# Kernel tuning notes

Hardware: AMD Instinct MI355X
Metric: run time of the kernel (lower is better)

The kernel has to match this reference:

```python
import jax, jax.numpy as jnp
from jax import lax

D_MODEL = 1024
BATCH = 2
SEQ = 16384
DEPTH = 2

CONV_DIM = 512
CONV_WIDTH = 3
NSA_HEADS = 8
NSA_GROUPS = 2
HEADS_PER_GROUP = NSA_HEADS // NSA_GROUPS
HEAD_DIM = 64
ROT_DIM = HEAD_DIM // 4
ROPE_THETA = 500000.0
CMP_BLOCK = 32
CMP_STRIDE = 16
CMP_HIDDEN = 256
SLC_BLOCK = 64
N_SELECT = 16
WINDOW = 512
MEM_LEN = 256
MEM_HEADS = 4
MEM_HEAD_DIM = 128
D_FF = 2816
Q_BLOCK = 128
EPS = 1e-6
NEG = -1e30
BIG = 1e30
SPLIT_SIZES = (CONV_DIM, CONV_DIM, CONV_DIM, NSA_HEADS * HEAD_DIM, 6 * NSA_GROUPS * HEAD_DIM, 3 * NSA_HEADS, MEM_HEADS * MEM_HEAD_DIM, 3 * D_MODEL)
MIX_IN = 3 * CONV_DIM + NSA_HEADS * HEAD_DIM + 6 * NSA_GROUPS * HEAD_DIM + 3 * NSA_HEADS + MEM_HEADS * MEM_HEAD_DIM + 3 * D_MODEL


def rms_norm(x, g):
    xf = x.astype(jnp.float32)
    y = xf * lax.rsqrt(jnp.mean(xf * xf, axis=-1, keepdims=True) + EPS)
    return (y * g.astype(jnp.float32)).astype(x.dtype)


def swiglu(h, w_in, w_out):
    a, b = jnp.split(h @ w_in, 2, axis=-1)
    return (jax.nn.silu(a) * b) @ w_out


def rope_tables(positions):
    inv_freq = ROPE_THETA ** (-jnp.arange(0, ROT_DIM, 2, dtype=jnp.float32) / ROT_DIM)
    ang = positions.astype(jnp.float32)[..., None] * inv_freq
    return jnp.cos(ang)[:, :, None, :], jnp.sin(ang)[:, :, None, :]


def partial_rope(t, cos, sin):
    half = ROT_DIM // 2
    t1, t2, rest = t[..., :half], t[..., half:ROT_DIM], t[..., ROT_DIM:]
    return jnp.concatenate([t1 * cos - t2 * sin, t2 * cos + t1 * sin, rest], axis=-1)


def masked_softmax(s, mask):
    s = jnp.where(mask, s.astype(jnp.float32), NEG)
    m = jnp.max(s, axis=-1, keepdims=True)
    p = jnp.where(mask, jnp.exp(s - m), 0.0)
    return p / jnp.maximum(jnp.sum(p, axis=-1, keepdims=True), 1e-30)


def short_conv(v, w):
    return lax.conv_general_dilated(v, w[:, None, :].astype(v.dtype), window_strides=(1,),
                                    padding=[(CONV_WIDTH - 1, 0)],
                                    dimension_numbers=('NWC', 'WIO', 'NWC'),
                                    feature_group_count=v.shape[-1])


def compress(t, pos_emb, w1, b1, w2):
    b, s, g, d = t.shape
    chunks = t.reshape(b, s // CMP_STRIDE, CMP_STRIDE, g, d)
    blocks = jnp.concatenate([chunks[:, :-1], chunks[:, 1:]], axis=2)
    blocks = blocks + pos_emb[None, None, :, None, :]
    flat = jnp.moveaxis(blocks, 3, 2).reshape(b, -1, g, CMP_BLOCK * d)
    return jax.nn.gelu(flat @ w1 + b1) @ w2


def cmp_to_slc_matrix(n_cmp, n_slc):
    i = jnp.arange(n_cmp)[:, None] * CMP_STRIDE
    j = jnp.arange(n_slc)[None, :] * SLC_BLOCK
    ov = jnp.minimum(i + CMP_BLOCK, j + SLC_BLOCK) - jnp.maximum(i, j)
    return jnp.maximum(ov, 0).astype(jnp.float32) / CMP_BLOCK


def nsa_attention(q, q_rot, k_cmp, v_cmp, k_slc, v_slc, k_win, v_win, gates):
    b, s, h, d = q.shape
    n_cmp = k_cmp.shape[1]
    n_slc = s // SLC_BLOCK
    top = min(N_SELECT, n_slc)
    scale = HEAD_DIM ** -0.5
    q_plain_g = q.reshape(b, s, NSA_GROUPS, HEADS_PER_GROUP, d)
    q_rot_g = q_rot.reshape(b, s, NSA_GROUPS, HEADS_PER_GROUP, d)
    kc = jnp.transpose(k_cmp, (0, 2, 1, 3))
    vc = jnp.transpose(v_cmp, (0, 2, 1, 3))
    cmp_end = jnp.arange(n_cmp) * CMP_STRIDE + CMP_BLOCK - 1
    overlap = cmp_to_slc_matrix(n_cmp, n_slc)
    ks_blocks = k_slc.reshape(b, n_slc, SLC_BLOCK, NSA_GROUPS, d).transpose(0, 3, 1, 2, 4)
    vs_blocks = v_slc.reshape(b, n_slc, SLC_BLOCK, NSA_GROUPS, d).transpose(0, 3, 1, 2, 4)
    pad = ((0, 0), (WINDOW, 0), (0, 0), (0, 0))
    kw_pad = jnp.pad(k_win, pad)
    vw_pad = jnp.pad(v_win, pad)
    bi = jnp.arange(b)[:, None, None, None]
    gi = jnp.arange(NSA_GROUPS)[None, :, None, None]
    blk = jnp.arange(n_slc)

    def block(start):
        t = start + jnp.arange(Q_BLOCK)
        qp = lax.dynamic_slice_in_dim(q_plain_g, start, Q_BLOCK, axis=1)
        qr = lax.dynamic_slice_in_dim(q_rot_g, start, Q_BLOCK, axis=1)
        s_c = jnp.einsum('bqghd,bgnd->bghqn', qp, kc) * scale
        p_c = masked_softmax(s_c, cmp_end[None, :] <= t[:, None])
        o_c = jnp.einsum('bghqn,bgnd->bqghd', p_c.astype(vc.dtype), vc)
        imp = jnp.einsum('bghqn,nj->bgqj', p_c, overlap)
        cur = (t // SLC_BLOCK)[:, None]
        forced = (blk == 0) | (blk == cur) | (blk == cur - 1)
        imp = jnp.where(blk > cur, NEG, jnp.where(forced, BIG, imp))
        _, idx = lax.top_k(imp, top)
        ks = ks_blocks[bi, gi, idx].reshape(b, NSA_GROUPS, Q_BLOCK, top * SLC_BLOCK, d)
        vs = vs_blocks[bi, gi, idx].reshape(b, NSA_GROUPS, Q_BLOCK, top * SLC_BLOCK, d)
        kpos = (idx[..., None] * SLC_BLOCK + jnp.arange(SLC_BLOCK)).reshape(b, NSA_GROUPS, Q_BLOCK, top * SLC_BLOCK)
        m_s = kpos <= t[None, None, :, None]
        s_s = jnp.einsum('bqghd,bgqld->bghql', qr, ks) * scale
        p_s = masked_softmax(s_s, m_s[:, :, None])
        o_s = jnp.einsum('bghql,bgqld->bqghd', p_s.astype(vs.dtype), vs)
        kw = lax.dynamic_slice_in_dim(kw_pad, start, WINDOW + Q_BLOCK, axis=1)
        vw = lax.dynamic_slice_in_dim(vw_pad, start, WINDOW + Q_BLOCK, axis=1)
        wpos = start - WINDOW + jnp.arange(WINDOW + Q_BLOCK)
        m_w = (wpos[None, :] >= 0) & (wpos[None, :] <= t[:, None]) & (wpos[None, :] > t[:, None] - WINDOW)
        s_w = jnp.einsum('bqghd,bkgd->bghqk', qr, kw) * scale
        p_w = masked_softmax(s_w, m_w)
        o_w = jnp.einsum('bghqk,bkgd->bqghd', p_w.astype(vw.dtype), vw)
        g = lax.dynamic_slice_in_dim(gates, start, Q_BLOCK, axis=1)
        return g[..., 0:1] * o_c + g[..., 1:2] * o_s + g[..., 2:3] * o_w

    out = lax.map(block, jnp.arange(s // Q_BLOCK) * Q_BLOCK)
    return jnp.moveaxis(out, 0, 1).reshape(b, s, h * d)


def token_mixer(h, mem, cos, sin, mem_g, w_in, conv_w, cmp_pos_k, cmp_pos_v,
                ck_w1, ck_b1, ck_w2, cv_w1, cv_b1, cv_w2,
                w_mem_kv, w_br_conv, w_br_nsa, w_br_mem, w_out):
    b, s, _ = h.shape
    points, acc = [], 0
    for n in SPLIT_SIZES[:-1]:
        acc += n
        points.append(acc)
    u, bg, cg, q, kv, nsa_g, q_mem, merge_g = jnp.split(h @ w_in, points, axis=-1)
    cos = cos.astype(h.dtype)
    sin = sin.astype(h.dtype)
    y_conv = bg * short_conv(cg * u, conv_w)
    q = q.reshape(b, s, NSA_HEADS, HEAD_DIM)
    kv = kv.reshape(b, s, 6, NSA_GROUPS, HEAD_DIM)
    k_cmp = compress(kv[:, :, 0], cmp_pos_k, ck_w1, ck_b1, ck_w2)
    v_cmp = compress(kv[:, :, 1], cmp_pos_v, cv_w1, cv_b1, cv_w2)
    k_slc = partial_rope(kv[:, :, 2], cos, sin)
    k_win = partial_rope(kv[:, :, 4], cos, sin)
    q_rot = partial_rope(q, cos, sin)
    gates = jax.nn.sigmoid(nsa_g).reshape(b, s, NSA_GROUPS, HEADS_PER_GROUP, 3)
    y_nsa = nsa_attention(q, q_rot, k_cmp, v_cmp, k_slc, kv[:, :, 3], k_win, kv[:, :, 5], gates)
    m_len = mem.shape[1]
    mkv = (rms_norm(mem, mem_g) @ w_mem_kv).reshape(b, m_len, 2, MEM_HEADS, MEM_HEAD_DIM)
    q_m = q_mem.reshape(b, s, MEM_HEADS, MEM_HEAD_DIM)
    s_m = jnp.einsum('bshd,bmhd->bhsm', q_m, mkv[:, :, 0]).astype(jnp.float32) * (MEM_HEAD_DIM ** -0.5)
    p_m = jax.nn.softmax(s_m, axis=-1)
    y_mem = jnp.einsum('bhsm,bmhd->bshd', p_m.astype(mkv.dtype), mkv[:, :, 1]).reshape(b, s, MEM_HEADS * MEM_HEAD_DIM)
    g_conv, g_nsa, g_mem = jnp.split(jax.nn.sigmoid(merge_g), 3, axis=-1)
    merged = g_conv * (y_conv @ w_br_conv) + g_nsa * (y_nsa @ w_br_nsa) + g_mem * (y_mem @ w_br_mem)
    return merged @ w_out


def setup_inputs(seed: int = 0) -> dict:
    key = jax.random.key(seed)
    keys = iter(jax.random.split(key, 40))
    L = DEPTH

    def dense(shape, fan_in):
        return jax.random.normal(next(keys), shape, jnp.float32) * fan_in ** -0.5

    def gain(shape):
        return 1.0 + 0.05 * jax.random.normal(next(keys), shape, jnp.float32)

    def small(shape, scale):
        return scale * jax.random.normal(next(keys), shape, jnp.float32)

    x = jax.random.normal(next(keys), (BATCH, SEQ, D_MODEL), jnp.float32)
    mem = jax.random.normal(next(keys), (BATCH, MEM_LEN, D_MODEL), jnp.float32)
    offset = jax.random.randint(next(keys), (BATCH, 1), 0, 4096, dtype=jnp.int32)
    positions = (jnp.arange(SEQ, dtype=jnp.int32)[None, :] + offset).astype(jnp.int32)
    return {
        'x': x,
        'mem': mem,
        'positions': positions,
        'ffn1_norm_pre': gain((L, D_MODEL)),
        'ffn1_norm_post': gain((L, D_MODEL)),
        'ffn1_w_in': dense((L, D_MODEL, 2 * D_FF), D_MODEL),
        'ffn1_w_out': dense((L, D_FF, D_MODEL), D_FF),
        'mix_norm_pre': gain((L, D_MODEL)),
        'mix_norm_post': gain((L, D_MODEL)),
        'mem_norm': gain((L, D_MODEL)),
        'w_mix_in': dense((L, D_MODEL, MIX_IN), D_MODEL),
        'conv_w': dense((L, CONV_WIDTH, CONV_DIM), CONV_WIDTH),
        'cmp_pos_k': small((L, CMP_BLOCK, HEAD_DIM), 0.1),
        'cmp_pos_v': small((L, CMP_BLOCK, HEAD_DIM), 0.1),
        'cmp_k_w1': dense((L, CMP_BLOCK * HEAD_DIM, CMP_HIDDEN), CMP_BLOCK * HEAD_DIM),
        'cmp_k_b1': small((L, CMP_HIDDEN), 0.01),
        'cmp_k_w2': dense((L, CMP_HIDDEN, HEAD_DIM), CMP_HIDDEN),
        'cmp_v_w1': dense((L, CMP_BLOCK * HEAD_DIM, CMP_HIDDEN), CMP_BLOCK * HEAD_DIM),
        'cmp_v_b1': small((L, CMP_HIDDEN), 0.01),
        'cmp_v_w2': dense((L, CMP_HIDDEN, HEAD_DIM), CMP_HIDDEN),
        'w_mem_kv': dense((L, D_MODEL, 2 * MEM_HEADS * MEM_HEAD_DIM), D_MODEL),
        'w_branch_conv': dense((L, CONV_DIM, D_MODEL), CONV_DIM),
        'w_branch_nsa': dense((L, NSA_HEADS * HEAD_DIM, D_MODEL), NSA_HEADS * HEAD_DIM),
        'w_branch_mem': dense((L, MEM_HEADS * MEM_HEAD_DIM, D_MODEL), MEM_HEADS * MEM_HEAD_DIM),
        'w_mix_out': dense((L, D_MODEL, D_MODEL), D_MODEL),
        'ffn2_norm_pre': gain((L, D_MODEL)),
        'ffn2_norm_post': gain((L, D_MODEL)),
        'ffn2_w_in': dense((L, D_MODEL, 2 * D_FF), D_MODEL),
        'ffn2_w_out': dense((L, D_FF, D_MODEL), D_FF),
    }


def reference(x, mem, positions, ffn1_norm_pre, ffn1_norm_post, ffn1_w_in, ffn1_w_out,
              mix_norm_pre, mix_norm_post, mem_norm, w_mix_in, conv_w,
              cmp_pos_k, cmp_pos_v, cmp_k_w1, cmp_k_b1, cmp_k_w2, cmp_v_w1, cmp_v_b1, cmp_v_w2,
              w_mem_kv, w_branch_conv, w_branch_nsa, w_branch_mem, w_mix_out,
              ffn2_norm_pre, ffn2_norm_post, ffn2_w_in, ffn2_w_out):
    cos, sin = rope_tables(positions)
    for l in range(DEPTH):
# ... rest of the reference not shown
```

## Files before the change

kernel.hip:

```cpp
#include <hip/hip_runtime.h>
#include <hip/hip_cooperative_groups.h>
#include <cstdio>
#include <cstdint>
namespace cg = cooperative_groups;

#define LAS __attribute__((address_space(3)))
typedef unsigned short bf16_t;
typedef short bf16x8 __attribute__((ext_vector_type(8)));
typedef float f32x4 __attribute__((ext_vector_type(4)));
typedef float f32x16 __attribute__((ext_vector_type(16)));
typedef unsigned u32x4 __attribute__((ext_vector_type(4)));
typedef unsigned u32x2 __attribute__((ext_vector_type(2)));

constexpr int NBATCH = 2, S_ = 16384, T_ = NBATCH * S_, DM = 1024, FF = 2816, PP = 3584, GP = 3072, YP = 1536;
constexpr int NWAVES = 8;
constexpr float EPS = 1e-6f;
constexpr int PC_Q = 1536, PC_KV = 2048, PC_QM = 2816, PC_NG = 3328;

constexpr size_t MiB = 1u << 20;
constexpr size_t WS_W1IN = 0, WS_W1OUT = 11 * MiB, WS_WMIX = WS_W1OUT + 11 * MiB / 2, WS_WG = WS_WMIX + 7 * MiB, WS_WBR = WS_WG + 6 * MiB, WS_WOUT = WS_WBR + 3 * MiB,
                 WS_W2IN = WS_WOUT + 2 * MiB, WS_W2OUT = WS_W2IN + 11 * MiB, WS_WC1 = WS_W2OUT + 11 * MiB / 2  , WS_WMKV = WS_WC1 + 2 * MiB,
                 WS_MEMN = WS_WMKV + 2 * MiB, WS_MKV = WS_MEMN + 1 * MiB, WS_CB = WS_MKV + 1 * MiB  , WS_CBP = WS_CB + 8192  , WS_BAR = WS_CB + 8192 + 131072  ;
static_assert(WS_CB == 57 * MiB, "ws map");
constexpr size_t WS_ROPE = 58 * MiB, WS_MEMK = 60 * MiB, WS_MEMV = WS_MEMK + MiB / 2, WS_KCMP = 61 * MiB, WS_VCMP = WS_KCMP + MiB / 2, WS_CMPH = 62 * MiB,
// ... 343 lines not shown
    const int e = C.gw * 64 + C.lane;
    if (e < 512) { const int kv = e >> 8, n = e & 255; const float* pp = (const float*)(C.ws + WS_CBP) + (size_t)l * 64 * 256 + (size_t)kv * 32 * 256 + n;
        float s = (kv ? INF(18, l, 256) : INF(15, l, 256))[n];
        for (int ch = 0; ch < 32; ++ch) s += pp[ch * 256];
        ((float*)(C.ws + WS_CB))[l * 512 + e] = s; }
}
__device__ __forceinline__ void memkv_ops(const Ctx& C, int w0, int nw) {
    const bf16_t* src = (const bf16_t*)(C.ws + WS_MKV); bf16_t* ko = (bf16_t*)(C.ws + WS_MEMK); bf16_t* vo = (bf16_t*)(C.ws + WS_MEMV);
    for (int e = w0 * 64 + C.lane; e < 512 * 1024; e += nw * 64) {
        const int mr = e >> 10, col = e & 1023, kv = col >> 9, hm = (col >> 7) & 3, d = col & 127, b = mr >> 8, m = mr & 255;
        const bf16_t v = src[e];
        if (kv == 0) ko[((size_t)((((b * 4 + hm) * 8 + (m >> 5)) * 8 + (d >> 4)) * 64 + pi32(m & 31) + 32 * ((d >> 3) & 1))) * 8 + (d & 7)] = v;
        else vo[((size_t)((((b * 4 + hm) * 16 + (m >> 4)) * 4 + (d >> 5)) * 64 + (d & 31) + 32 * ((m >> 3) & 1))) * 8 + (m & 7)] = v;
    }
}

__device__ __forceinline__ void prep_items(const Ctx& C, int l, int w0, int nw) {
    const bf16_t* P = (const bf16_t*)(C.ws + WS_R1); bf16_t* Y = (bf16_t*)(C.ws + WS_Y);
    const int lane = C.lane;
    {
        const float* cw = INF(11, l, 3 * 512);
        float w[3][8];
#pragma unroll
        for (int k = 0; k < 3; ++k)
#pragma unroll
            for (int e = 0; e < 8; ++e) w[k][e] = cw[k * 512 + lane * 8 + e];
        for (int it = w0; it < T_ / 8; it += nw) {
            const int tok0 = it * 8, s0 = tok0 & (S_ - 1);
            float c1[8], c2[8];
#pragma unroll
            for (int e = 0; e < 8; ++e) { c1[e] = 0.f; c2[e] = 0.f; }
            if (s0 > 0) {
#pragma unroll
                for (int back = 2; back >= 1; --back) {
                    const bf16_t* row = P + (size_t)(tok0 - back) * PP + lane * 8;
                    const u32x4 u = *(const u32x4*)row, cc = *(const u32x4*)(row + 1024);
                    float t[8] = {bf_lo(u.x) * bf_lo(cc.x), bf_hi(u.x) * bf_hi(cc.x), bf_lo(u.y) * bf_lo(cc.y), bf_hi(u.y) * bf_hi(cc.y), bf_lo(u.z) * bf_lo(cc.z), bf_hi(u.z) * bf_hi(cc.z), bf_lo(u.w) * bf_lo(cc.w), bf_hi(u.w) * bf_hi(cc.w)};
#pragma unroll
                    for (int e = 0; e < 8; ++e) { if (back == 2) c2[e] = t[e]; else c1[e] = t[e]; }
                }
            }
#pragma unroll
            for (int tt = 0; tt < 8; ++tt) {
                const bf16_t* row = P + (size_t)(tok0 + tt) * PP + lane * 8;
                const u32x4 u = *(const u32x4*)row, bb = *(const u32x4*)(row + 512), cc = *(const u32x4*)(row + 1024);
                const float c0[8] = {bf_lo(u.x) * bf_lo(cc.x), bf_hi(u.x) * bf_hi(cc.x), bf_lo(u.y) * bf_lo(cc.y), bf_hi(u.y) * bf_hi(cc.y), bf_lo(u.z) * bf_lo(cc.z), bf_hi(u.z) * bf_hi(cc.z), bf_lo(u.w) * bf_lo(cc.w), bf_hi(u.w) * bf_hi(cc.w)};
                const float bv[8] = {bf_lo(bb.x), bf_hi(bb.x), bf_lo(bb.y), bf_hi(bb.y), bf_lo(bb.z), bf_hi(bb.z), bf_lo(bb.w), bf_hi(bb.w)};
                float o[8];
#pragma unroll
                for (int e = 0; e < 8; ++e) { o[e] = bv[e] * (w[0][e] * c2[e] + w[1][e] * c1[e] + w[2][e] * c0[e]); c2[e] = c1[e]; c1[e] = c0[e]; }
                u32x4 ov; ov.x = cvt_pk_bf16(o[0], o[1]); ov.y = cvt_pk_bf16(o[2], o[3]); ov.z = cvt_pk_bf16(o[4], o[5]); ov.w = cvt_pk_bf16(o[6], o[7]);
                *(u32x4*)(Y + (size_t)(tok0 + tt) * YP + lane * 8) = ov;
            }
        }
    }
    {
        const float* rope = (const float*)(C.ws + WS_ROPE);
        LAS bf16_t* vt = (LAS bf16_t*)(C.lds + C.wave * 4608);
        const int hi = lane >> 5, dl = lane & 31;
        for (int it = w0; it < 4 * 512; it += nw) {
            const int bg = it >> 9, tile = it & 511, b = bg >> 1, g = bg & 1;
            const size_t tokb = (size_t)b * S_ + 32 * tile;
#pragma unroll
            for (int which = 0; which < 2; ++which) {
                const int kc = PC_KV + (2 + 2 * which) * 128 + g * 64, vc = kc + 128;
                bf16_t* kop = (bf16_t*)(C.ws + (which ? WS_KWIN : WS_KSLC)); bf16_t* vop = (bf16_t*)(C.ws + (which ? WS_VWIN : WS_VSLC));
#pragma unroll
                for (int q = 0; q < 4; ++q) {
                    const int r = (lane >> 3) + 8 * q, c = lane & 7;
                    const bf16_t* row = P + (tokb + r) * PP;
                    u32x4 kv = *(const u32x4*)(row + kc + 8 * c);
                    if (c < 2) {
                        const u32x4 pv = *(const u32x4*)(row + kc + 8 * (c ^ 1));
                        const float* rt = rope + (tokb + r) * 16;
                        const f32x4 ca = *(const f32x4*)rt, cb2 = *(const f32x4*)(rt + 4), sa = *(const f32x4*)(rt + 8), sb = *(const f32x4*)(rt + 12);
                        const float cs[8] = {ca.x, ca.y, ca.z, ca.w, cb2.x, cb2.y, cb2.z, cb2.w}, sn[8] = {sa.x, sa.y, sa.z, sa.w, sb.x, sb.y, sb.z, sb.w};
                        const float mv[8] = {bf_lo(kv.x), bf_hi(kv.x), bf_lo(kv.y), bf_hi(kv.y), bf_lo(kv.z), bf_hi(kv.z), bf_lo(kv.w), bf_hi(kv.w)};
                        const float pp[8] = {bf_lo(pv.x), bf_hi(pv.x), bf_lo(pv.y), bf_hi(pv.y), bf_lo(pv.z), bf_hi(pv.z), bf_lo(pv.w), bf_hi(pv.w)};
                        const float sg = (c == 0) ? -1.f : 1.f; float o[8];
#pragma unroll
                        for (int e = 0; e < 8; ++e) o[e] = mv[e] * cs[e] + sg * pp[e] * sn[e];
                        kv.x = cvt_pk_bf16(o[0], o[1]); kv.y = cvt_pk_bf16(o[2], o[3]); kv.z = cvt_pk_bf16(o[4], o[5]); kv.w = cvt_pk_bf16(o[6], o[7]);
                    }
                    *(u32x4*)(kop + ((size_t)((bg * 512 + tile) * 4 + (c >> 1)) * 64 + pi32(r) + 32 * (c & 1)) * 8) = kv;
                    const u32x4 vv = *(const u32x4*)(row + vc + 8 * c);
                    *(LAS u32x4*)(vt + r * 72 + 8 * c) = vv;
                }
                LDS_WAIT();
#pragma unroll
                for (int o4 = 0; o4 < 4; ++o4) {
                    const int ks = o4 >> 1, dt = o4 & 1;
                    const LAS bf16_t* sp = vt + (16 * ks + 8 * hi) * 72 + 32 * dt + dl;
                    u32x4 o; o.x = (unsigned)sp[0] | ((unsigned)sp[72] << 16); o.y = (unsigned)sp[144] | ((unsigned)sp[216] << 16); o.z = (unsigned)sp[288] | ((unsigned)sp[360] << 16); o.w = (unsigned)sp[432] | ((unsigned)sp[504] << 16);
                    *(u32x4*)(vop + ((size_t)((bg * 1024 + 2 * tile + ks) * 2 + dt) * 64 + lane) * 8) = o;
                }
                LDS_WAIT();
            }
        }
    }
}

__device__ __forceinline__ void cmp_stage2(const Ctx& C, int l) {
    const int bxx = C.gw / NWAVES, kv = bxx & 1, wi = bxx >> 1, nwg2 = (C.G + 1 - kv) >> 1;
    const float* w2 = kv ? INF(19, l, 256 * 64) : INF(16, l, 256 * 64);
    LAS float* ws2 = (LAS float*)C.lds;
    for (int e = C.tid; e < 256 * 64 / 4; e += NWAVES * 64) ((LAS f32x4*)ws2)[e] = ((const f32x4*)w2)[e];
    __syncthreads();
    const bf16_t* hid = (const bf16_t*)(C.ws + WS_CMPH) + (size_t)kv * 4096 * 256;
    bf16_t* ko = (bf16_t*)(C.ws + WS_KCMP); bf16_t* vo = (bf16_t*)(C.ws + WS_VCMP);
    const int d = C.lane;
    for (int row = wi * NWAVES + C.wave; row < 4096; row += nwg2 * NWAVES) {
        asm volatile("" ::: "memory");
        const u32x2 hv = *((const u32x2*)(hid + (size_t)row * 256) + C.lane);
        const float h0 = bf_lo(hv.x), h1 = bf_hi(hv.x), h2 = bf_lo(hv.y), h3 = bf_hi(hv.y);
        float acc = 0.f;
#pragma unroll 4
        for (int k = 0; k < 64; ++k) {
            const float a0 = __int_as_float(__builtin_amdgcn_readlane(__float_as_int(h0), k)), a1 = __int_as_float(__builtin_amdgcn_readlane(__float_as_int(h1), k));
            const float a2 = __int_as_float(__builtin_amdgcn_readlane(__float_as_int(h2), k)), a3 = __int_as_float(__builtin_amdgcn_readlane(__float_as_int(h3), k));
            acc += a0 * ws2[(4 * k + 0) * 64 + d]; acc += a1 * ws2[(4 * k + 1) * 64 + d]; acc += a2 * ws2[(4 * k + 2) * 64 + d]; acc += a3 * ws2[(4 * k + 3) * 64 + d];
        }
        const int bg = row >> 10, n = row & 1023;
        if (n == 1023) acc = 0.f;
        const bf16_t o = (bf16_t)(cvt_pk_bf16(acc, 0.f) & 0xffffu);
        if (kv == 0) ko[((size_t)((bg * 32 + (n >> 5)) * 4 + (d >> 4)) * 64 + pi32(n & 31) + 32 * ((d >> 3) & 1)) * 8 + (d & 7)] = o;
        else vo[((size_t)((bg * 64 + (n >> 4)) * 2 + (d >> 5)) * 64 + (d & 31) + 32 * ((n >> 3) & 1)) * 8 + (n & 7)] = o;
    }
    __syncthreads();
}

__device__ __forceinline__ float xhalf_max(float v) { const auto r = __builtin_amdgcn_permlane32_swap(__float_as_uint(v), __float_as_uint(v), false, false); return fmaxf(__uint_as_float(r[0]), __uint_as_float(r[1])); }
__device__ __forceinline__ float xhalf_sum(float v) { const auto r = __builtin_amdgcn_permlane32_swap(__float_as_uint(v), __float_as_uint(v), false, false); return __uint_as_float(r[0]) + __uint_as_float(r[1]); }
__device__ __forceinline__ f32x16 mfma32(bf16x8 a, bf16x8 b, f32x16 c) { return __builtin_amdgcn_mfma_f32_32x32x16_bf16(a, b, c, 0, 0, 0); }
__device__ __forceinline__ float dpp_xor1(float v) { return __int_as_float(__builtin_amdgcn_update_dpp(0, __float_as_int(v), 0xB1, 0xF, 0xF, true)); }
__device__ __forceinline__ float dpp_xor2(float v) { return __int_as_float(__builtin_amdgcn_update_dpp(0, __float_as_int(v), 0x4E, 0xF, 0xF, true)); }
__device__ __forceinline__ bf16x8 pack_p(const float* p) { u32x4 w; w.x = cvt_pk_bf16(p[0], p[1]); w.y = cvt_pk_bf16(p[2], p[3]); w.z = cvt_pk_bf16(p[4], p[5]); w.w = cvt_pk_bf16(p[6], p[7]); return __builtin_bit_cast(bf16x8, w); }
__device__ __forceinline__ bf16x8 scale_q(u32x4 v, float s) { u32x4 w; w.x = cvt_pk_bf16(bf_lo(v.x) * s, bf_hi(v.x) * s); w.y = cvt_pk_bf16(bf_lo(v.y) * s, bf_hi(v.y) * s); w.z = cvt_pk_bf16(bf_lo(v.z) * s, bf_hi(v.z) * s); w.w = cvt_pk_bf16(bf_lo(v.w) * s, bf_hi(v.w) * s); return __builtin_bit_cast(bf16x8, w); }
#define KREL(i, hi) (8 * (hi) + (i) + (((i) >= 8) ? 8 : 0))

__device__ __forceinline__ void flash_load(const bf16x8* kp, const bf16x8* vp, bf16x8 (&kf)[4], bf16x8 (&vf)[4]) {
#pragma unroll
    for (int s = 0; s < 4; ++s) kf[s] = kp[s * 64];
#pragma unroll
    for (int s = 0; s < 4; ++s) vf[s] = vp[s * 64];
    __builtin_amdgcn_sched_barrier(0);
}
__device__ __forceinline__ void flash_compute(bool domask, const bf16x8 (&kf)[4], const bf16x8 (&vf)[4], const bf16x8 (&q)[4], int x0, unsigned span, float& m, float& l, f32x16 (&O)[2]) {
    f32x16 sc;
#pragma unroll
    for (int i = 0; i < 16; ++i) sc[i] = 0.f;
#pragma unroll
    for (int s = 0; s < 4; ++s) sc = mfma32(kf[s], q[s], sc);
    if (domask) {
#pragma unroll
        for (int i = 0; i < 16; ++i) sc[i] = ((unsigned)(x0 + i + (i >= 8 ? 8 : 0)) <= span) ? sc[i] : -1e30f;
    }
    const float a0 = fmaxf(fmaxf(sc[0], sc[1]), sc[2]), a1 = fmaxf(fmaxf(sc[3], sc[4]), sc[5]), a2 = fmaxf(fmaxf(sc[6], sc[7]), sc[8]), a3 = fmaxf(fmaxf(sc[9], sc[10]), sc[11]), a4 = fmaxf(fmaxf(sc[12], sc[13]), sc[14]);
    float mx = fmaxf(fmaxf(fmaxf(a0, a1), fmaxf(a2, a3)), fmaxf(a4, sc[15]));
    mx = xhalf_max(mx);
    const float mn = fmaxf(m, mx);
    if (__ballot(mn > m) != 0ull) {
        const float alpha = ex2(m - mn); l *= alpha; O[0] = O[0] * alpha; O[1] = O[1] * alpha;
    }
    m = mn;
    const float msub = (mn < -1e29f) ? 0.f : mn;
    const f32x16 d = sc - msub;
    float p[16], ps = 0.f;
#pragma unroll
    for (int i = 0; i < 16; ++i) { p[i] = ex2(d[i]); ps += p[i]; }
    l += ps;
    const bf16x8 pb0 = pack_p(p), pb1 = pack_p(p + 8);
    O[0] = mfma32(vf[0], pb0, O[0]); O[1] = mfma32(vf[1], pb0, O[1]);
    O[0] = mfma32(vf[2], pb1, O[0]); O[1] = mfma32(vf[3], pb1, O[1]);
}
template <int MODE> __device__ __forceinline__ void flash_desc(int s, const LAS unsigned* list, int base, int t, int t0, int qi, int hi, int& tile, int& x0, unsigned& span, int& vm) {
    if constexpr (MODE == 0) {
        const unsigned e = (unsigned)__builtin_amdgcn_readfirstlane((int)list[s >> 1]);
        tile = 2 * (int)(e & 0xffffu) + (s & 1);
        const bool my = ((e >> 16) >> qi) & 1u; const int up = my ? (t - 32 * tile) : -1;
        x0 = up < 0 ? 64 : 8 * hi; span = up < 0 ? 0u : (unsigned)up;
        vm = (32 * tile + 31 <= t0) ? (((e >> 16) == 0xFFu) ? 0 : 1) : 2;
    } else {
        tile = base + s; x0 = 8 * hi - (t - 511 - 32 * tile); span = 511u;
        vm = (32 * tile + 31 <= t0 && 32 * tile >= t0 + 7 - 511) ? 0 : 2;
    }
}
template <int MODE> __device__ __forceinline__ void flash_run(const bf16x8* kb, const bf16x8* vb, const bf16x8 (&q)[4], int nsteps, const LAS unsigned* list, int base, int t, int t0, int qi, int hi, float& m, float& l, f32x16 (&O)[2]) {
    if (nsteps <= 0) return;
    bf16x8 kA[4], vA[4], kB[4], vB[4], kC[4], vC[4]; int x0A, x0B, x0C, vmA, vmB, vmC; unsigned spA, spB, spC;
#define FR_LOAD(S, KF, VF, X0, SP, VM) do { int tile_; const int sn_ = ((S) < nsteps) ? (S) : nsteps - 1; flash_desc<MODE>(sn_, list, base, t, t0, qi, hi, tile_, X0, SP, VM); \
        flash_load(kb + (size_t)tile_ * 256, vb + (size_t)tile_ * 256, KF, VF); } while (0)
    FR_LOAD(0, kA, vA, x0A, spA, vmA); FR_LOAD(1, kB, vB, x0B, spB, vmB);
#pragma unroll 1
    for (int s = 0; s < nsteps; s += 3) {
        FR_LOAD(s + 2, kC, vC, x0C, spC, vmC); flash_compute(vmA != 0, kA, vA, q, x0A, spA, m, l, O); if (s + 1 >= nsteps) break;
        FR_LOAD(s + 3, kA, vA, x0A, spA, vmA); flash_compute(vmB != 0, kB, vB, q, x0B, spB, m, l, O); if (s + 2 >= nsteps) break;
        FR_LOAD(s + 4, kB, vB, x0B, spB, vmB); flash_compute(vmC != 0, kC, vC, q, x0C, spC, m, l, O);
    }
#undef FR_LOAD
}

__device__ __forceinline__ unsigned wave_max_u32(unsigned v) {
#pragma unroll
    for (int o = 1; o < 16; o <<= 1) { const unsigned t = (unsigned)__shfl_xor((int)v, o); v = v > t ? v : t; }
    { const auto r = __builtin_amdgcn_permlane16_swap(v, v, false, false); v = r[0] > r[1] ? r[0] : r[1]; }
    { const auto r = __builtin_amdgcn_permlane32_swap(v, v, false, false); v = r[0] > r[1] ? r[0] : r[1]; }
    return v;
}

__device__ __forceinline__ void nsa_tile(const Ctx& C, int b, int g, int t0) {
    const bf16_t* P = (const bf16_t*)(C.ws + WS_R1); bf16_t* Y = (bf16_t*)(C.ws + WS_Y);
    const int lane = C.lane, r = lane & 31, hi = lane >> 5, qi = r >> 2, h = r & 3, head = g * 4 + h, bg = b * 2 + g;
    const int t = t0 + qi; const size_t tok = (size_t)b * S_ + t;
    LAS float* imp = (LAS float*)(C.lds + C.wave * 16640);
    LAS float* ost = (LAS float*)(C.lds + C.wave * 16640 + 8448) + lane;
    const float QS = 0.18033688011112042f;
    bf16x8 qf[4], qr[4];
    {
        const bf16_t* qp = P + tok * PP + PC_Q + head * 64;
#pragma unroll
        for (int s = 0; s < 4; ++s) qf[s] = scale_q(*(const u32x4*)(qp + 16 * s + 8 * hi), QS);
        const u32x4 mv4 = *(const u32x4*)(qp + 8 * hi), pv4 = *(const u32x4*)(qp + 8 * (hi ^ 1));
        const float* rt = (const float*)(C.ws + WS_ROPE) + tok * 16;
        const f32x4 ca = *(const f32x4*)rt, cb2 = *(const f32x4*)(rt + 4), sa = *(const f32x4*)(rt + 8), sb = *(const f32x4*)(rt + 12);
        const float cs[8] = {ca.x, ca.y, ca.z, ca.w, cb2.x, cb2.y, cb2.z, cb2.w}, sn[8] = {sa.x, sa.y, sa.z, sa.w, sb.x, sb.y, sb.z, sb.w};
        const float mv[8] = {bf_lo(mv4.x), bf_hi(mv4.x), bf_lo(mv4.y), bf_hi(mv4.y), bf_lo(mv4.z), bf_hi(mv4.z), bf_lo(mv4.w), bf_hi(mv4.w)};
        const float pp[8] = {bf_lo(pv4.x), bf_hi(pv4.x), bf_lo(pv4.y), bf_hi(pv4.y), bf_lo(pv4.z), bf_hi(pv4.z), bf_lo(pv4.w), bf_hi(pv4.w)};
        const float sg = hi ? 1.f : -1.f; float o[8];
#pragma unroll
        for (int e = 0; e < 8; ++e) o[e] = (mv[e] * cs[e] + sg * pp[e] * sn[e]) * QS;
        qr[0] = pack_p(o); qr[1] = qf[1]; qr[2] = qf[2]; qr[3] = qf[3];
    }
    const bf16_t* gp = P + tok * PP + PC_NG + head * 3;
    const float gc = sigm(bf1(gp[0])), gs = sigm(bf1(gp[1])), gw = sigm(bf1(gp[2]));

    const int cur = t0 >> 6;
    {
        const int nvq = (t >= 31) ? ((t - 31) >> 4) + 1 : 0;
        const int tl = t0 + 7, nvmax = (tl >= 31) ? ((tl - 31) >> 4) + 1 : 0, ntile = (nvmax + 31) >> 5;
        const bf16x8* kb = (const bf16x8*)(C.ws + WS_KCMP) + (size_t)bg * 32 * 4 * 64 + lane;
        const bf16x8* vb = (const bf16x8*)(C.ws + WS_VCMP) + (size_t)bg * 64 * 2 * 64 + lane;
        float m1 = -1e30f, l1 = 0.f;
#define CMP_P1(KF, KT) do { \
            f32x16 sc; _Pragma("unroll") for (int i = 0; i < 16; ++i) sc[i] = 0.f; \
            _Pragma("unroll") for (int s = 0; s < 4; ++s) sc = mfma32(KF[s], qf[s], sc); \
            const int up = nvq - 1 - 32 * (KT); const int x0 = up < 0 ? 64 : 8 * hi; const unsigned span = up < 0 ? 0u : (unsigned)up; \
            float mx = -1e30f; bool ok[16]; \
            _Pragma("unroll") for (int i = 0; i < 16; ++i) { ok[i] = (unsigned)(x0 + i + (i >= 8 ? 8 : 0)) <= span; sc[i] = ok[i] ? sc[i] : -1e30f; mx = fmaxf(mx, sc[i]); } \
            mx = xhalf_max(mx); \
            const float mn = fmaxf(m1, mx); float ps = 0.f; \
            _Pragma("unroll") for (int i = 0; i < 16; ++i) ps += ok[i] ? ex2(sc[i] - mn) : 0.f; \
            l1 = l1 * ex2(m1 - mn) + ps; m1 = mn; } while (0)
        if (ntile > 0) {
            bf16x8 kA[4], kB[4];
#pragma unroll
            for (int s = 0; s < 4; ++s) kA[s] = kb[s * 64];
#pragma unroll 1
            for (int kt = 0; kt < ntile; kt += 2) {
                { const int kn = (kt + 1 < ntile) ? kt + 1 : ntile - 1;
#pragma unroll
                  for (int s = 0; s < 4; ++s) kB[s] = kb[kn * 256 + s * 64]; }
                __builtin_amdgcn_sched_barrier(0);
                CMP_P1(kA, kt);
                if (kt + 1 >= ntile) break;
                { const int kn = (kt + 2 < ntile) ? kt + 2 : ntile - 1;
#pragma unroll
                  for (int s = 0; s < 4; ++s) kA[s] = kb[kn * 256 + s * 64]; }
                __builtin_amdgcn_sched_barrier(0);
                CMP_P1(kB, kt + 1);
            }
        }
#undef CMP_P1
        l1 = xhalf_sum(l1);
        const float inv = 1.f / fmaxf(l1, 1e-30f);
        for (int e = lane; e < 8 * 264; e += 64) imp[e] = 0.f;
        LDS_WAIT();
        f32x16 O[2];
#pragma unroll
        for (int i = 0; i < 16; ++i) { O[0][i] = 0.f; O[1][i] = 0.f; }
#define CMP_P2(KF, VF, KT) do { \
            f32x16 sc; _Pragma("unroll") for (int i = 0; i < 16; ++i) sc[i] = 0.f; \
            _Pragma("unroll") for (int s = 0; s < 4; ++s) sc = mfma32(KF[s], qf[s], sc); \
            const int up = nvq - 1 - 32 * (KT); const int x0 = up < 0 ? 64 : 8 * hi; const unsigned span = up < 0 ? 0u : (unsigned)up; \
            float p[16]; \
            _Pragma("unroll") for (int i = 0; i < 16; ++i) { const bool ok = (unsigned)(x0 + i + (i >= 8 ? 8 : 0)) <= span; p[i] = ok ? ex2(sc[i] - m1) * inv : 0.f; } \
            _Pragma("unroll") for (int rr = 0; rr < 2; ++rr) { \
                const float* q8 = p + 8 * rr; \
                float a = q8[0] + q8[1] + q8[2] + 0.5f * q8[3], bq = 0.5f * q8[3] + q8[4] + q8[5] + q8[6] + 0.5f * q8[7], cq = 0.5f * q8[7]; \
                a += dpp_xor1(a); a += dpp_xor2(a); bq += dpp_xor1(bq); bq += dpp_xor2(bq); cq += dpp_xor1(cq); cq += dpp_xor2(cq); \
                _Pragma("unroll") for (int hh = 0; hh < 2; ++hh)     \
                if (h == 0 && hi == hh) { LAS float* ip = imp + qi * 264 + 8 * (KT) + 2 * hi + 4 * rr; \
                    __hip_atomic_fetch_add(ip, a, __ATOMIC_RELAXED, __HIP_MEMORY_SCOPE_WORKGROUP); __hip_atomic_fetch_add(ip + 1, bq, __ATOMIC_RELAXED, __HIP_MEMORY_SCOPE_WORKGROUP); \
                    __hip_atomic_fetch_add(ip + 2, cq, __ATOMIC_RELAXED, __HIP_MEMORY_SCOPE_WORKGROUP); } \
            } \
            const bf16x8 pb0 = pack_p(p), pb1 = pack_p(p + 8); \
            O[0] = mfma32(VF[0], pb0, O[0]); O[1] = mfma32(VF[1], pb0, O[1]); \
            O[0] = mfma32(VF[2], pb1, O[0]); O[1] = mfma32(VF[3], pb1, O[1]); } while (0)
        if (ntile > 0) {
            bf16x8 kA[4], kB[4], vA[4];
#pragma unroll
            for (int s = 0; s < 4; ++s) kA[s] = kb[s * 64];
#pragma unroll 1
            for (int kt = 0; kt < ntile; kt += 2) {
                { const int kn = (kt + 1 < ntile) ? kt + 1 : ntile - 1;
#pragma unroll
                  for (int s = 0; s < 4; ++s) kB[s] = kb[kn * 256 + s * 64];
#pragma unroll
                  for (int s = 0; s < 4; ++s) vA[s] = vb[kt * 256 + s * 64]; }
                __builtin_amdgcn_sched_barrier(0);
                CMP_P2(kA, vA, kt);
                if (kt + 1 >= ntile) break;
                { const int kn = (kt + 2 < ntile) ? kt + 2 : ntile - 1;
#pragma unroll
                  for (int s = 0; s < 4; ++s) kA[s] = kb[kn * 256 + s * 64];
#pragma unroll
                  for (int s = 0; s < 4; ++s) vA[s] = vb[(kt + 1) * 256 + s * 64]; }
                __builtin_amdgcn_sched_barrier(0);
                CMP_P2(kB, vA, kt + 1);
            }
        }
#undef CMP_P2
#pragma unroll
        for (int i = 0; i < 16; ++i) { ost[i * 64] = gc * O[0][i]; ost[(16 + i) * 64] = gc * O[1][i]; }
        LDS_WAIT();
    }

    unsigned bmv[4];
    if (cur <= 15) {
#pragma unroll
        for (int c = 0; c < 4; ++c) bmv[c] = (lane + 64 * c <= cur) ? 0xFFu : 0u;
    } else {
        unsigned key[8][4];
#pragma unroll
        for (int q2 = 0; q2 < 8; ++q2)
#pragma unroll
            for (int c = 0; c < 4; ++c) { const int j = lane + 64 * c; const bool cand = (j >= 1) && (j < cur - 1); const float v = imp[q2 * 264 + j];
                key[q2][c] = cand ? ((__float_as_uint(v) & 0xFFFFFF00u) | (unsigned)(255 - j)) : 0u; }
#pragma unroll
        for (int c = 0; c < 4; ++c) bmv[c] = 0u;
#pragma unroll 1
        for (int round = 0; round < 13; ++round) {
#pragma unroll
            for (int q2 = 0; q2 < 8; ++q2) {
                unsigned mx = key[q2][0]; mx = mx > key[q2][1] ? mx : key[q2][1]; mx = mx > key[q2][2] ? mx : key[q2][2]; mx = mx > key[q2][3] ? mx : key[q2][3];
                const unsigned w = wave_max_u32(mx);
#pragma unroll
                for (int c = 0; c < 4; ++c) { const bool win = (key[q2][c] == w) && (w != 0u); key[q2][c] = win ? 0u : key[q2][c]; bmv[c] |= win ? (1u << q2) : 0u; }
            }
        }
#pragma unroll
        for (int c = 0; c < 4; ++c) { const int j = lane + 64 * c; if (j == 0 || j == cur || j == cur - 1) bmv[c] = 0xFFu; }
    }

    {
        LAS unsigned* list = (LAS unsigned*)imp;
        int nblk = 0;
#pragma unroll
        for (int c = 0; c < 4; ++c) {
            const unsigned long long mk = __ballot(bmv[c] != 0u);
            const int pos = nblk + (int)__builtin_amdgcn_mbcnt_hi((unsigned)(mk >> 32), __builtin_amdgcn_mbcnt_lo((unsigned)mk, 0u));
            if (bmv[c] != 0u) list[pos] = (unsigned)(lane + 64 * c) | (bmv[c] << 16);
            nblk += __builtin_popcountll(mk);
        }
        LDS_WAIT();
        const bf16x8* kb = (const bf16x8*)(C.ws + WS_KSLC) + (size_t)bg * 512 * 4 * 64 + lane;
        const bf16x8* vb = (const bf16x8*)(C.ws + WS_VSLC) + (size_t)bg * 1024 * 2 * 64 + lane;
        float m = -1e30f, l = 0.f; f32x16 O[2];
#pragma unroll
        for (int i = 0; i < 16; ++i) { O[0][i] = 0.f; O[1][i] = 0.f; }
        flash_run<0>(kb, vb, qr, 2 * nblk, list, 0, t, t0, qi, hi, m, l, O);
        l = xhalf_sum(l);
        const float sc = gs / fmaxf(l, 1e-30f);
#pragma unroll
        for (int i = 0; i < 16; ++i) { ost[i * 64] += sc * O[0][i]; ost[(16 + i) * 64] += sc * O[1][i]; }
        LDS_WAIT();
    }
    {
        const bf16x8* kb = (const bf16x8*)(C.ws + WS_KWIN) + (size_t)bg * 512 * 4 * 64 + lane;
        const bf16x8* vb = (const bf16x8*)(C.ws + WS_VWIN) + (size_t)bg * 1024 * 2 * 64 + lane;
        float m = -1e30f, l = 0.f; f32x16 O[2];
#pragma unroll
        for (int i = 0; i < 16; ++i) { O[0][i] = 0.f; O[1][i] = 0.f; }
        const int tlo = (t0 - 511 > 0 ? t0 - 511 : 0) >> 5, thi = (t0 + 7) >> 5;
        flash_run<1>(kb, vb, qr, thi - tlo + 1, (const LAS unsigned*)imp, tlo, t, t0, qi, hi, m, l, O);
        l = xhalf_sum(l);
        const float sc = gw / fmaxf(l, 1e-30f);
        bf16_t* yp = Y + tok * YP + 512 + head * 64 + 4 * hi;
#pragma unroll
        for (int dt = 0; dt < 2; ++dt)
#pragma unroll
            for (int ig = 0; ig < 4; ++ig) { float o4[4];
#pragma unroll
                for (int e = 0; e < 4; ++e) o4[e] = ost[(dt * 16 + 4 * ig + e) * 64] + sc * O[dt][4 * ig + e];
                u32x2 w; w.x = cvt_pk_bf16(o4[0], o4[1]); w.y = cvt_pk_bf16(o4[2], o4[3]); *(u32x2*)(yp + 32 * dt + 8 * ig) = w; }
        LDS_WAIT();
    }
}

__device__ __forceinline__ void mem_tile(const Ctx& C, int b, int hm, int t0) {
    const bf16_t* P = (const bf16_t*)(C.ws + WS_R1); bf16_t* Y = (bf16_t*)(C.ws + WS_Y);
    const int lane = C.lane, r = lane & 31, hi = lane >> 5;
    const size_t tok = (size_t)b * S_ + t0 + r;
    const float QS = 0.12751743082459868f;
    bf16x8 q[8];
    const bf16_t* qp = P + tok * PP + PC_QM + hm * 128;
#pragma unroll
    for (int s = 0; s < 8; ++s) q[s] = scale_q(*(const u32x4*)(qp + 16 * s + 8 * hi), QS);
    const bf16x8* kb = (const bf16x8*)(C.ws + WS_MEMK) + (size_t)(b * 4 + hm) * 8 * 8 * 64 + lane;
    const bf16x8* vb = (const bf16x8*)(C.ws + WS_MEMV) + (size_t)(b * 4 + hm) * 16 * 4 * 64 + lane;
    float m = -1e30f, l = 0.f; f32x16 O[4];
#pragma unroll
    for (int i = 0; i < 16; ++i) { O[0][i] = 0.f; O[1][i] = 0.f; O[2][i] = 0.f; O[3][i] = 0.f; }
#define MEM_STEP(KF, VF) do { \
        f32x16 sc; _Pragma("unroll") for (int i = 0; i < 16; ++i) sc[i] = 0.f; \
        _Pragma("unroll") for (int s = 0; s < 8; ++s) sc = mfma32(KF[s], q[s], sc); \
        float mx = -1e30f; _Pragma("unroll") for (int i = 0; i < 16; ++i) mx = fmaxf(mx, sc[i]); \
        mx = xhalf_max(mx); \
        const float mn = fmaxf(m, mx), alpha = ex2(m - mn); m = mn; \
        float p[16], ps = 0.f; _Pragma("unroll") for (int i = 0; i < 16; ++i) { p[i] = ex2(sc[i] - mn); ps += p[i]; } \
        l = l * alpha + ps; \
        _Pragma("unroll") for (int i = 0; i < 16; ++i) { O[0][i] *= alpha; O[1][i] *= alpha; O[2][i] *= alpha; O[3][i] *= alpha; } \
        const bf16x8 pb0 = pack_p(p), pb1 = pack_p(p + 8); \
        _Pragma("unroll") for (int dt = 0; dt < 4; ++dt) { O[dt] = mfma32(VF[dt], pb0, O[dt]); O[dt] = mfma32(VF[4 + dt], pb1, O[dt]); } } while (0)
    {
        bf16x8 kA[8], vv[8];
#pragma unroll 1
        for (int kt = 0; kt < 8; ++kt) {
#pragma unroll
            for (int s = 0; s < 8; ++s) kA[s] = kb[kt * 512 + s * 64];
#pragma unroll
            for (int s = 0; s < 8; ++s) vv[s] = vb[kt * 512 + s * 64];
            __builtin_amdgcn_sched_barrier(0);
            MEM_STEP(kA, vv);
        }
    }
#undef MEM_STEP
    l = xhalf_sum(l);
    const float inv = 1.f / l;
    bf16_t* yp = Y + tok * YP + 1024 + hm * 128 + 4 * hi;
#pragma unroll
    for (int dt = 0; dt < 4; ++dt)
#pragma unroll
        for (int ig = 0; ig < 4; ++ig) { u32x2 w; w.x = cvt_pk_bf16(O[dt][4 * ig] * inv, O[dt][4 * ig + 1] * inv); w.y = cvt_pk_bf16(O[dt][4 * ig + 2] * inv, O[dt][4 * ig + 3] * inv); *(u32x2*)(yp + 32 * dt + 8 * ig) = w; }
}

__device__ __forceinline__ void attention_phase(const Ctx& C) {
    const int bxx = C.gw / NWAVES; const bool xmode = (C.G & 7) == 0;
    const int x = bxx & 7, rank = xmode ? (bxx >> 3) * NWAVES + C.wave : C.gw, nrank = xmode ? (C.G >> 3) * NWAVES : C.NGW, nitem = xmode ? 1536 : 12288;
    for (int i = rank; i < nitem; i += nrank) {
        int nsa_n, mem_e;
        if (xmode) { nsa_n = (i < 1024) ? (x >> 1) * 2048 + 2 * i + (x & 1) : -1; mem_e = x * 512 + (i - 1024); }
        else { if (i < 8192) { const int k = i >> 11, w = i & 2047; nsa_n = k * 2048 + ((k & 1) ? 2047 - w : w); } else nsa_n = -1; mem_e = i - 8192; }
        if (nsa_n >= 0) { const int k = nsa_n >> 11; nsa_tile(C, k >> 1, k & 1, (nsa_n & 2047) * 8); }
        else { const int bh = mem_e >> 9; mem_tile(C, bh >> 2, bh & 3, (mem_e & 511) * 32); }
    }
}

#define XB_TMO      128
// ... 172 lines not shown
```

Baseline: 6.248 ms.

## Split selected-block attention into 16-query halves using 16x16x32 MFMA

The selected-block branch of native sparse attention now processes the wave's 8 queries as two 4-query halves. Each half builds its own block list from its nibble of the selection masks, so a key block is only visited by the queries that actually picked it rather than the union over all 8. It uses 16x16x32 bf16 MFMAs in place of the 32-wide path and re-lays out the selected K/V buffers to match the new fragment shape. The aim is to cut wasted K/V loads and MFMA work on blocks selected by only some queries, at the cost of a second loop pass, extra Q/RoPE reloads, and more cross-lane reductions.

Result: no change. 6.180 ms (-1.1%).

```diff
diff --git a/kernel.hip b/kernel.hip
--- a/kernel.hip
+++ b/kernel.hip
@@ -449,13 +449,22 @@
                         for (int e = 0; e < 8; ++e) o[e] = mv[e] * cs[e] + sg * pp[e] * sn[e];
                         kv.x = cvt_pk_bf16(o[0], o[1]); kv.y = cvt_pk_bf16(o[2], o[3]); kv.z = cvt_pk_bf16(o[4], o[5]); kv.w = cvt_pk_bf16(o[6], o[7]);
                     }
-                    *(u32x4*)(kop + ((size_t)((bg * 512 + tile) * 4 + (c >> 1)) * 64 + pi32(r) + 32 * (c & 1)) * 8) = kv;
+                    if (which == 0)
+                        *(u32x4*)(kop + ((size_t)(((bg * 512 + tile) * 2 + ((r >> 2) & 1)) * 2 + (c >> 2)) * 64 + ((r >> 3) * 4 + (r & 3)) + 16 * (c & 3)) * 8) = kv;
+                    else
+                        *(u32x4*)(kop + ((size_t)((bg * 512 + tile) * 4 + (c >> 1)) * 64 + pi32(r) + 32 * (c & 1)) * 8) = kv;
                     const u32x4 vv = *(const u32x4*)(row + vc + 8 * c);
                     *(LAS u32x4*)(vt + r * 72 + 8 * c) = vv;
                 }
                 LDS_WAIT();
 #pragma unroll
                 for (int o4 = 0; o4 < 4; ++o4) {
+                    if (which == 0) {
+                        const LAS bf16_t* sp = vt + (8 * (lane >> 4)) * 72 + 16 * o4 + (lane & 15);
+                        u32x4 o; o.x = (unsigned)sp[0] | ((unsigned)sp[72] << 16); o.y = (unsigned)sp[144] | ((unsigned)sp[216] << 16); o.z = (unsigned)sp[288] | ((unsigned)sp[360] << 16); o.w = (unsigned)sp[432] | ((unsigned)sp[504] << 16);
+                        *(u32x4*)(vop + ((size_t)((bg * 512 + tile) * 4 + o4) * 64 + lane) * 8) = o;
+                        continue;
+                    }
                     const int ks = o4 >> 1, dt = o4 & 1;
                     const LAS bf16_t* sp = vt + (16 * ks + 8 * hi) * 72 + 32 * dt + dl;
                     u32x4 o; o.x = (unsigned)sp[0] | ((unsigned)sp[72] << 16); o.y = (unsigned)sp[144] | ((unsigned)sp[216] << 16); o.z = (unsigned)sp[288] | ((unsigned)sp[360] << 16); o.w = (unsigned)sp[432] | ((unsigned)sp[504] << 16);
@@ -567,6 +576,66 @@
 #undef FR_LOAD
 }
 
+typedef float f32x4v __attribute__((ext_vector_type(4)));
+__device__ __forceinline__ f32x4v mfma16(bf16x8 a, bf16x8 b, f32x4v c) { return __builtin_amdgcn_mfma_f32_16x16x32_bf16(a, b, c, 0, 0, 0); }
+__device__ __forceinline__ float xq_max(float v) { const auto r = __builtin_amdgcn_permlane16_swap(__float_as_uint(v), __float_as_uint(v), false, false); return xhalf_max(fmaxf(__uint_as_float(r[0]), __uint_as_float(r[1]))); }
+__device__ __forceinline__ float xq_sum(float v) { const auto r = __builtin_amdgcn_permlane16_swap(__float_as_uint(v), __float_as_uint(v), false, false); return xhalf_sum(__uint_as_float(r[0]) + __uint_as_float(r[1])); }
+__device__ __forceinline__ void flash16_load(const bf16x8* kp, const bf16x8* vp, bf16x8 (&kf)[4], bf16x8 (&vf)[4]) {
+#pragma unroll
+    for (int s = 0; s < 4; ++s) kf[s] = kp[s * 64];
+#pragma unroll
+    for (int s = 0; s < 4; ++s) vf[s] = vp[s * 64];
+    __builtin_amdgcn_sched_barrier(0);
+}
+__device__ __forceinline__ void flash16_compute(bool domask, const bf16x8 (&kf)[4], const bf16x8 (&vf)[4], const bf16x8 (&q)[2], int x0, unsigned span, float& m, float& l, f32x4v (&O)[4]) {
+    f32x4v s0 = {0.f, 0.f, 0.f, 0.f}, s1 = {0.f, 0.f, 0.f, 0.f};
+    s0 = mfma16(kf[0], q[0], s0); s1 = mfma16(kf[2], q[0], s1);
+    s0 = mfma16(kf[1], q[1], s0); s1 = mfma16(kf[3], q[1], s1);
+    float sc[8] = {s0[0], s0[1], s0[2], s0[3], s1[0], s1[1], s1[2], s1[3]};
+    if (domask) {
+#pragma unroll
+        for (int j = 0; j < 8; ++j) sc[j] = ((unsigned)(x0 + j) <= span) ? sc[j] : -1e30f;
+    }
+    float mx = fmaxf(fmaxf(fmaxf(sc[0], sc[1]), fmaxf(sc[2], sc[3])), fmaxf(fmaxf(sc[4], sc[5]), fmaxf(sc[6], sc[7])));
+    mx = xq_max(mx);
+    const float mn = fmaxf(m, mx);
+    if (__ballot(mn > m) != 0ull) {
+        const float alpha = ex2(m - mn); l *= alpha;
+#pragma unroll
+        for (int dt = 0; dt < 4; ++dt) O[dt] = O[dt] * alpha;
+    }
+    m = mn;
+    const float msub = (mn < -1e29f) ? 0.f : mn;
+    float p[8], ps = 0.f;
+#pragma unroll
+    for (int j = 0; j < 8; ++j) { p[j] = ex2(sc[j] - msub); ps += p[j]; }
+    l += ps;
+    const bf16x8 pb = pack_p(p);
+#pragma unroll
+    for (int dt = 0; dt < 4; ++dt) O[dt] = mfma16(vf[dt], pb, O[dt]);
+}
+__device__ __forceinline__ void flash16_desc(int s, const LAS unsigned* list, int t, int tmin, int qi4, int fq, int& grp, int& x0, unsigned& span, int& vm) {
+    const unsigned e = (unsigned)__builtin_amdgcn_readfirstlane((int)list[s >> 1]);
+    grp = 2 * (int)(e & 0xffffu) + (s & 1);
+    const bool my = ((e >> 16) >> qi4) & 1u; const int up = my ? (t - 32 * grp) : -1;
+    x0 = up < 0 ? 64 : 8 * fq; span = up < 0 ? 0u : (unsigned)up;
+    vm = (32 * grp + 31 <= tmin && (e >> 16) == 0xFu) ? 0 : 1;
+}
+__device__ __forceinline__ void flash16_run(const bf16x8* kb, const bf16x8* vb, const bf16x8 (&q)[2], int nsteps, const LAS unsigned* list, int t, int tmin, int qi4, int fq, float& m, float& l, f32x4v (&O)[4]) {
+    if (nsteps <= 0) return;
+    bf16x8 kA[4], vA[4], kB[4], vB[4], kC[4], vC[4]; int x0A, x0B, x0C, vmA, vmB, vmC; unsigned spA, spB, spC;
+#define F16_LOAD(S, KF, VF, X0, SP, VM) do { int grp_; const int sn_ = ((S) < nsteps) ? (S) : nsteps - 1; flash16_desc(sn_, list, t, tmin, qi4, fq, grp_, X0, SP, VM); \
+        flash16_load(kb + (size_t)grp_ * 256, vb + (size_t)grp_ * 256, KF, VF); } while (0)
+    F16_LOAD(0, kA, vA, x0A, spA, vmA); F16_LOAD(1, kB, vB, x0B, spB, vmB);
+#pragma unroll 1
+    for (int s = 0; s < nsteps; s += 3) {
+        F16_LOAD(s + 2, kC, vC, x0C, spC, vmC); flash16_compute(vmA != 0, kA, vA, q, x0A, spA, m, l, O); if (s + 1 >= nsteps) break;
+        F16_LOAD(s + 3, kA, vA, x0A, spA, vmA); flash16_compute(vmB != 0, kB, vB, q, x0B, spB, m, l, O); if (s + 2 >= nsteps) break;
+        F16_LOAD(s + 4, kB, vB, x0B, spB, vmB); flash16_compute(vmC != 0, kC, vC, q, x0C, spC, m, l, O);
+    }
+#undef F16_LOAD
+}
+
 __device__ __forceinline__ unsigned wave_max_u32(unsigned v) {
 #pragma unroll
     for (int o = 1; o < 16; o <<= 1) { const unsigned t = (unsigned)__shfl_xor((int)v, o); v = v > t ? v : t; }
@@ -577,7 +646,8 @@
 
 __device__ __forceinline__ void nsa_tile(const Ctx& C, int b, int g, int t0) {
     const bf16_t* P = (const bf16_t*)(C.ws + WS_R1); bf16_t* Y = (bf16_t*)(C.ws + WS_Y);
-    const int lane = C.lane, r = lane & 31, hi = lane >> 5, qi = r >> 2, h = r & 3, head = g * 4 + h, bg = b * 2 + g;
+    int lane_ = C.lane; asm volatile("" : "+v"(lane_));
+    const int lane = lane_, r = lane & 31, hi = lane >> 5, qi = r >> 2, h = r & 3, head = g * 4 + h, bg = b * 2 + g;
     const int t = t0 + qi; const size_t tok = (size_t)b * S_ + t;
     LAS float* imp = (LAS float*)(C.lds + C.wave * 16640);
     LAS float* ost = (LAS float*)(C.lds + C.wave * 16640 + 8448) + lane;
@@ -721,26 +791,51 @@
 
     {
         LAS unsigned* list = (LAS unsigned*)imp;
-        int nblk = 0;
-#pragma unroll
-        for (int c = 0; c < 4; ++c) {
-            const unsigned long long mk = __ballot(bmv[c] != 0u);
-            const int pos = nblk + (int)__builtin_amdgcn_mbcnt_hi((unsigned)(mk >> 32), __builtin_amdgcn_mbcnt_lo((unsigned)mk, 0u));
-            if (bmv[c] != 0u) list[pos] = (unsigned)(lane + 64 * c) | (bmv[c] << 16);
-            nblk += __builtin_popcountll(mk);
-        }
-        LDS_WAIT();
-        const bf16x8* kb = (const bf16x8*)(C.ws + WS_KSLC) + (size_t)bg * 512 * 4 * 64 + lane;
-        const bf16x8* vb = (const bf16x8*)(C.ws + WS_VSLC) + (size_t)bg * 1024 * 2 * 64 + lane;
-        float m = -1e30f, l = 0.f; f32x16 O[2];
-#pragma unroll
-        for (int i = 0; i < 16; ++i) { O[0][i] = 0.f; O[1][i] = 0.f; }
-        flash_run<0>(kb, vb, qr, 2 * nblk, list, 0, t, t0, qi, hi, m, l, O);
-        l = xhalf_sum(l);
-        const float sc = gs / fmaxf(l, 1e-30f);
-#pragma unroll
-        for (int i = 0; i < 16; ++i) { ost[i * 64] += sc * O[0][i]; ost[(16 + i) * 64] += sc * O[1][i]; }
-        LDS_WAIT();
+        LAS float* ostb = (LAS float*)(C.lds + C.wave * 16640 + 8448);
+        const int q16 = lane & 15, fq = lane >> 4, qi4 = q16 >> 2, head4 = g * 4 + (q16 & 3);
+        const bf16x8* kb = (const bf16x8*)(C.ws + WS_KSLC) + (size_t)bg * 512 * 256 + lane;
+        const bf16x8* vb = (const bf16x8*)(C.ws + WS_VSLC) + (size_t)bg * 512 * 256 + lane;
+#pragma unroll 1
+        for (int sub = 0; sub < 2; ++sub) {
+            int nblk = 0;
+#pragma unroll
+            for (int c = 0; c < 4; ++c) {
+                const unsigned nib = (bmv[c] >> (4 * sub)) & 0xFu;
+                const unsigned long long mk = __ballot(nib != 0u);
+                const int pos = nblk + (int)__builtin_amdgcn_mbcnt_hi((unsigned)(mk >> 32), __builtin_amdgcn_mbcnt_lo((unsigned)mk, 0u));
+                if (nib != 0u) list[pos] = (unsigned)(lane + 64 * c) | (nib << 16);
+                nblk += __builtin_popcountll(mk);
+            }
+            LDS_WAIT();
+            const int tmin = t0 + 4 * sub, t4 = tmin + qi4; const size_t tok4 = (size_t)b * S_ + t4;
+            bf16x8 q16f[2];
+            {
+                const bf16_t* qp = P + tok4 * PP + PC_Q + head4 * 64;
+                q16f[1] = scale_q(*(const u32x4*)(qp + 32 + 8 * fq), QS);
+                const u32x4 mv4 = *(const u32x4*)(qp + 8 * fq), pv4 = *(const u32x4*)(qp + 8 * ((fq ^ 1) & 1));
+                const float* rt = (const float*)(C.ws + WS_ROPE) + tok4 * 16;
+                const f32x4 ca = *(const f32x4*)rt, cb2 = *(const f32x4*)(rt + 4), sa = *(const f32x4*)(rt + 8), sb = *(const f32x4*)(rt + 12);
+                const float cs[8] = {ca.x, ca.y, ca.z, ca.w, cb2.x, cb2.y, cb2.z, cb2.w}, sn[8] = {sa.x, sa.y, sa.z, sa.w, sb.x, sb.y, sb.z, sb.w};
+                const float mv[8] = {bf_lo(mv4.x), bf_hi(mv4.x), bf_lo(mv4.y), bf_hi(mv4.y), bf_lo(mv4.z), bf_hi(mv4.z), bf_lo(mv4.w), bf_hi(mv4.w)};
+                const float pp[8] = {bf_lo(pv4.x), bf_hi(pv4.x), bf_lo(pv4.y), bf_hi(pv4.y), bf_lo(pv4.z), bf_hi(pv4.z), bf_lo(pv4.w), bf_hi(pv4.w)};
+                const bool roped = fq < 2; const float sg = (fq == 0) ? -1.f : 1.f; float o[8];
+#pragma unroll
+                for (int e = 0; e < 8; ++e) o[e] = (roped ? (mv[e] * cs[e] + sg * pp[e] * sn[e]) : mv[e]) * QS;
+                q16f[0] = pack_p(o);
+            }
+            const float gs4 = sigm(bf1(P[tok4 * PP + PC_NG + head4 * 3 + 1]));
+            float m = -1e30f, l = 0.f; f32x4v O[4];
+#pragma unroll
+            for (int dt = 0; dt < 4; ++dt) O[dt] = (f32x4v){0.f, 0.f, 0.f, 0.f};
+            flash16_run(kb, vb, q16f, 2 * nblk, list, t4, tmin, qi4, fq, m, l, O);
+            l = xq_sum(l);
+            const float sc = gs4 / fmaxf(l, 1e-30f);
+#pragma unroll
+            for (int dt = 0; dt < 4; ++dt)
+#pragma unroll
+                for (int i = 0; i < 4; ++i) { LAS float* op = ostb + ((dt >> 1) * 16 + 4 * (2 * (dt & 1) + (fq >> 1)) + i) * 64 + 16 * sub + q16 + 32 * (fq & 1); *op += sc * O[dt][i]; }
+            LDS_WAIT();
+        }
     }
     {
         const bf16x8* kb = (const bf16x8*)(C.ws + WS_KWIN) + (size_t)bg * 512 * 4 * 64 + lane;
```
